# Kernel tuning notes

Hardware: AMD Instinct MI355X
Metric: run time of the kernel (lower is better)

## Reference

```python
"""Hybrid bidirectional encoder layer (DEPTH layers) applied to two request groups with shared weights.

Per layer (sandwich RMSNorm + adaLN shift/scale/gate from the conditioning vector c around every sub-layer):
  1. half-step SwiGLU FFN (residual weight 1/2)
  2. parallel token mixing on one normalised input: ONE combined input projection whose columns are split into
     [MLA q-latent | MLA kv-latent | MLA shared rotary key | RG-LRU x-branch | RG-LRU gelu-gate branch |
      attention merge gate | LRU merge gate]; branch A = multi-head latent attention (bidirectional),
     branch B = centred short conv + bidirectional RG-LRU; each branch projected to D_MODEL, merged by
     per-channel sigmoid gates, then ONE output projection
  3. half-step SwiGLU FFN (residual weight 1/2)
Inputs : x_prompt (BATCH, SEQ, D_MODEL), x_sample (DEC_BATCH, DEC_SEQ, D_MODEL),
         c_prompt (BATCH, D_MODEL), c_sample (DEC_BATCH, D_MODEL), weights stacked over DEPTH.
Outputs: (y_prompt (BATCH, SEQ, D_MODEL), y_sample (DEC_BATCH, DEC_SEQ, D_MODEL)).
"""
import jax, jax.numpy as jnp
from jax import lax

D_MODEL = 1024
BATCH = 16
SEQ = 2048
DEPTH = 1
DEC_BATCH = 16
DEC_SEQ = 4096

N_HEADS = 8
QK_NOPE_DIM = 64
QK_ROPE_DIM = 32
QK_DIM = QK_NOPE_DIM + QK_ROPE_DIM
V_HEAD_DIM = 64
Q_LORA_RANK = 256
KV_LORA_RANK = 128
ATTN_WIDTH = N_HEADS * V_HEAD_DIM
ROPE_THETA = 10000.0
Q_BLOCK = 128
LRU_WIDTH = D_MODEL
LRU_BLOCKS = 8
LRU_BLOCK_DIM = LRU_WIDTH // LRU_BLOCKS
CONV_WIDTH = 4
LRU_C = 8.0
N_DIRECTIONS = 2
D_FF = 2816
FFN_RESIDUAL = 0.5
N_SUBLAYERS = 3
EPS = 1e-6
SPLIT_POINTS = (
    Q_LORA_RANK,
    Q_LORA_RANK + KV_LORA_RANK,
    Q_LORA_RANK + KV_LORA_RANK + QK_ROPE_DIM,
    Q_LORA_RANK + KV_LORA_RANK + QK_ROPE_DIM + LRU_WIDTH,
    Q_LORA_RANK + KV_LORA_RANK + QK_ROPE_DIM + 2 * LRU_WIDTH,
    Q_LORA_RANK + KV_LORA_RANK + QK_ROPE_DIM + 2 * LRU_WIDTH + D_MODEL,
)
COMBINED_WIDTH = Q_LORA_RANK + KV_LORA_RANK + QK_ROPE_DIM + 2 * LRU_WIDTH + 2 * D_MODEL


def rmsnorm(x, g):
    xf = x.astype(jnp.float32)
    y = xf * lax.rsqrt(jnp.mean(xf * xf, axis=-1, keepdims=True) + EPS)
    return (y * g.astype(jnp.float32)).astype(x.dtype)


def rope_tables(seq_len):
    inv = 1.0 / (ROPE_THETA ** (jnp.arange(0, QK_ROPE_DIM, 2, dtype=jnp.float32) / QK_ROPE_DIM))
    ang = jnp.arange(seq_len, dtype=jnp.float32)[:, None] * inv[None, :]
    return jnp.cos(ang), jnp.sin(ang)


def apply_rope(x, cos, sin):
    x1, x2 = jnp.split(x.astype(jnp.float32), 2, axis=-1)
    c = cos[None, :, None, :]
    s = sin[None, :, None, :]
    return jnp.concatenate([x1 * c - x2 * s, x2 * c + x1 * s], axis=-1).astype(x.dtype)


def swiglu(h, w_gu, w_down):
    g, u = jnp.split(h @ w_gu, 2, axis=-1)
    return (jax.nn.silu(g) * u) @ w_down


def bidir_attention(q, k, v):
    b, s = q.shape[0], q.shape[1]
    nb = s // Q_BLOCK
    qb = q.reshape(b, nb, Q_BLOCK, N_HEADS, QK_DIM).transpose(1, 0, 2, 3, 4)
    scale = QK_DIM ** -0.5

    def one_block(qblk):
        sc = jnp.einsum("bqhd,bkhd->bhqk", qblk, k, preferred_element_type=jnp.float32) * scale
        p = jax.nn.softmax(sc, axis=-1)
        return jnp.einsum("bhqk,bkhd->bqhd", p.astype(v.dtype), v)

    o = lax.map(one_block, qb)
    return o.transpose(1, 0, 2, 3, 4).reshape(b, s, ATTN_WIDTH)


def mla_branch(c_q, c_kv, k_rope, cos, sin, g_q_norm, g_kv_norm, w_q_b, w_kv_b, w_attn_o):
    b, s = c_q.shape[0], c_q.shape[1]
    q = (rmsnorm(c_q, g_q_norm) @ w_q_b).reshape(b, s, N_HEADS, QK_DIM)
    q = jnp.concatenate([q[..., :QK_NOPE_DIM], apply_rope(q[..., QK_NOPE_DIM:], cos, sin)], axis=-1)
    kv = (rmsnorm(c_kv, g_kv_norm) @ w_kv_b).reshape(b, s, N_HEADS, QK_NOPE_DIM + V_HEAD_DIM)
    k_nope, v = kv[..., :QK_NOPE_DIM], kv[..., QK_NOPE_DIM:]
    k_r = apply_rope(k_rope[:, :, None, :], cos, sin)
    k = jnp.concatenate([k_nope, jnp.broadcast_to(k_r, (b, s, N_HEADS, QK_ROPE_DIM))], axis=-1)
    return bidir_attention(q, k, v) @ w_attn_o


def centred_depthwise_conv(x, w, bias):
    s = x.shape[1]
    left = (CONV_WIDTH - 1) // 2
    right = CONV_WIDTH - 1 - left
    xp = jnp.pad(x, ((0, 0), (left, right), (0, 0)))
    out = bias + xp[:, 0:s, :] * w[0]
    for j in range(1, CONV_WIDTH):
        out = out + xp[:, j:j + s, :] * w[j]
    return out


def block_diag_linear(x, w, bias):
    b, s = x.shape[0], x.shape[1]
    xb = x.reshape(b, s, LRU_BLOCKS, LRU_BLOCK_DIM)
    return jnp.einsum("bsnd,nde->bsne", xb, w).reshape(b, s, LRU_WIDTH) + bias


def rglru_direction(x, w_a, b_a, w_i, b_i, lam, reverse):
    r = jax.nn.sigmoid(block_diag_linear(x, w_a, b_a).astype(jnp.float32))
    i = jax.nn.sigmoid(block_diag_linear(x, w_i, b_i).astype(jnp.float32))
    log_a = -LRU_C * r * jax.nn.softplus(-lam.astype(jnp.float32))
    a = jnp.exp(log_a)
    u = jnp.sqrt(-jnp.expm1(2.0 * log_a)) * (i * x.astype(jnp.float32))

    def combine(e1, e2):
        a1, b1 = e1
        a2, b2 = e2
        return a1 * a2, a2 * b1 + b2

    _, h = lax.associative_scan(combine, (a, u), axis=1, reverse=reverse)
    return h


def encoder_layer(x, c, cos, sin, w_ada, b_ada, g_pre, g_post, w_ffn1_gu, w_ffn1_down, w_in,
                  g_q_norm, g_kv_norm, w_q_b, w_kv_b, w_attn_o, conv_w, conv_b,
                  lru_w_a, lru_b_a, lru_w_i, lru_b_i, lru_lambda, w_lru_o, w_out,
                  w_ffn2_gu, w_ffn2_down):
    b = x.shape[0]
    mod = (jax.nn.silu(c) @ w_ada + b_ada).reshape(b, N_SUBLAYERS, 3, D_MODEL)
    shift = mod[:, :, 0, None, :]
    scl = mod[:, :, 1, None, :]
    gate = mod[:, :, 2, None, :]

    h = rmsnorm(x, g_pre[0]) * (1.0 + scl[:, 0]) + shift[:, 0]
    f = rmsnorm(swiglu(h, w_ffn1_gu, w_ffn1_down), g_post[0])
    x = x + FFN_RESIDUAL * gate[:, 0] * f

    h = rmsnorm(x, g_pre[1]) * (1.0 + scl[:, 1]) + shift[:, 1]
    z = h @ w_in
    c_q, c_kv, k_rope, x_lru, y_lru, g_att, g_lru = jnp.split(z, SPLIT_POINTS, axis=-1)
    o_att = mla_branch(c_q, c_kv, k_rope, cos, sin, g_q_norm, g_kv_norm, w_q_b, w_kv_b, w_attn_o)
    xc = centred_depthwise_conv(x_lru, conv_w, conv_b)
    h_lru = (rglru_direction(xc, lru_w_a[0], lru_b_a[0], lru_w_i[0], lru_b_i[0], lru_lambda[0], False)
             + rglru_direction(xc, lru_w_a[1], lru_b_a[1], lru_w_i[1], lru_b_i[1], lru_lambda[1], True))
    o_lru = (h_lru.astype(x.dtype) * jax.nn.gelu(y_lru)) @ w_lru_o
    merged = jax.nn.sigmoid(g_att) * o_att + jax.nn.sigmoid(g_lru) * o_lru
    m = rmsnorm(merged @ w_out, g_post[1])
    x = x + gate[:, 1] * m

    h = rmsnorm(x, g_pre[2]) * (1.0 + scl[:, 2]) + shift[:, 2]
    f = rmsnorm(swiglu(h, w_ffn2_gu, w_ffn2_down), g_post[2])
    return x + FFN_RESIDUAL * gate[:, 2] * f


def setup_inputs(seed: int = 0) -> dict:
    key = jax.random.key(seed)
    ks = jax.random.split(key, 32)
    f32 = jnp.float32

    def normal(k, shape, scale):
        return jax.random.normal(k, shape, f32) * scale

    u = jax.random.uniform(ks[24], (DEPTH, N_DIRECTIONS, LRU_WIDTH), f32, minval=0.9, maxval=0.999)
    a_base = u ** (1.0 / LRU_C)
    lru_lambda = jnp.log(a_base) - jnp.log1p(-a_base)
    return {
        "x_prompt": normal(ks[0], (BATCH, SEQ, D_MODEL), 1.0),
        "x_sample": normal(ks[1], (DEC_BATCH, DEC_SEQ, D_MODEL), 1.0),
        "c_prompt": normal(ks[2], (BATCH, D_MODEL), 1.0),
        "c_sample": normal(ks[3], (DEC_BATCH, D_MODEL), 1.0),
        "w_ada": normal(ks[4], (DEPTH, D_MODEL, N_SUBLAYERS * 3 * D_MODEL), 0.5 * D_MODEL ** -0.5),
        "b_ada": normal(ks[5], (DEPTH, N_SUBLAYERS * 3 * D_MODEL), 0.02),
        "g_pre": 1.0 + normal(ks[6], (DEPTH, N_SUBLAYERS, D_MODEL), 0.05),
        "g_post": 1.0 + normal(ks[7], (DEPTH, N_SUBLAYERS, D_MODEL), 0.05),
        "w_ffn1_gu": normal(ks[8], (DEPTH, D_MODEL, 2 * D_FF), D_MODEL ** -0.5),
        "w_ffn1_down": normal(ks[9], (DEPTH, D_FF, D_MODEL), D_FF ** -0.5),
        "w_in": normal(ks[10], (DEPTH, D_MODEL, COMBINED_WIDTH), D_MODEL ** -0.5),
        "g_q_norm": 1.0 + normal(ks[11], (DEPTH, Q_LORA_RANK), 0.05),
        "g_kv_norm": 1.0 + normal(ks[12], (DEPTH, KV_LORA_RANK), 0.05),
        "w_q_b": normal(ks[13], (DEPTH, Q_LORA_RANK, N_HEADS * QK_DIM), Q_LORA_RANK ** -0.5),
        "w_kv_b": normal(ks[14], (DEPTH, KV_LORA_RANK, N_HEADS * (QK_NOPE_DIM + V_HEAD_DIM)), KV_LORA_RANK ** -0.5),
        "w_attn_o": normal(ks[15], (DEPTH, ATTN_WIDTH, D_MODEL), ATTN_WIDTH ** -0.5),
        "conv_w": normal(ks[16], (DEPTH, CONV_WIDTH, LRU_WIDTH), CONV_WIDTH ** -0.5),
        "conv_b": normal(ks[17], (DEPTH, LRU_WIDTH), 0.02),
        "lru_w_a": normal(ks[18], (DEPTH, N_DIRECTIONS, LRU_BLOCKS, LRU_BLOCK_DIM, LRU_BLOCK_DIM), LRU_BLOCK_DIM ** -0.5),
        "lru_b_a": normal(ks[19], (DEPTH, N_DIRECTIONS, LRU_WIDTH), 0.1),
        "lru_w_i": normal(ks[20], (DEPTH, N_DIRECTIONS, LRU_BLOCKS, LRU_BLOCK_DIM, LRU_BLOCK_DIM), LRU_BLOCK_DIM ** -0.5),
        "lru_b_i": normal(ks[21], (DEPTH, N_DIRECTIONS, LRU_WIDTH), 0.1),
        "lru_lambda": lru_lambda,
        "w_lru_o": normal(ks[22], (DEPTH, LRU_WIDTH, D_MODEL), LRU_WIDTH ** -0.5),
        "w_out": normal(ks[23], (DEPTH, D_MODEL, D_MODEL), D_MODEL ** -0.5),
        "w_ffn2_gu": normal(ks[25], (DEPTH, D_MODEL, 2 * D_FF), D_MODEL ** -0.5),
        "w_ffn2_down": normal(ks[26], (DEPTH, D_FF, D_MODEL), D_FF ** -0.5),
    }


def reference(x_prompt, x_sample, c_prompt, c_sample, w_ada, b_ada, g_pre, g_post, w_ffn1_gu,
              w_ffn1_down, w_in, g_q_norm, g_kv_norm, w_q_b, w_kv_b, w_attn_o, conv_w, conv_b,
              lru_w_a, lru_b_a, lru_w_i, lru_b_i, lru_lambda, w_lru_o, w_out, w_ffn2_gu, w_ffn2_down):
    cos_p, sin_p = rope_tables(x_prompt.shape[1])
    cos_s, sin_s = rope_tables(x_sample.shape[1])
    y_prompt = x_prompt
    y_sample = x_sample
    for l in range(DEPTH):
        layer_params = (w_ada[l], b_ada[l], g_pre[l], g_post[l], w_ffn1_gu[l], w_ffn1_down[l], w_in[l],
                        g_q_norm[l], g_kv_norm[l], w_q_b[l], w_kv_b[l], w_attn_o[l], conv_w[l], conv_b[l],
                        lru_w_a[l], lru_b_a[l], lru_w_i[l], lru_b_i[l], lru_lambda[l], w_lru_o[l], w_out[l],
                        w_ffn2_gu[l], w_ffn2_down[l])
        y_prompt = encoder_layer(y_prompt, c_prompt, cos_p, sin_p, *layer_params)
        y_sample = encoder_layer(y_sample, c_sample, cos_s, sin_s, *layer_params)
    return (y_prompt, y_sample)
```

## Files before the change

kernel.hip:

```cpp
#include <hip/hip_runtime.h>
#include <hip/hip_cooperative_groups.h>
#include <cstdio>
#include <cstdint>
namespace cg = cooperative_groups;
#ifndef MK_SP2_ALL
#define MK_SP2_ALL false
#endif

#define LAS __attribute__((address_space(3)))
typedef unsigned short bf16_t;
typedef short bf16x8 __attribute__((ext_vector_type(8)));
typedef short v4i16_t __attribute__((ext_vector_type(4)));
typedef float f32x4 __attribute__((ext_vector_type(4)));
typedef float f32x2 __attribute__((ext_vector_type(2)));
typedef unsigned u32x4 __attribute__((ext_vector_type(4)));
typedef unsigned u32x2 __attribute__((ext_vector_type(2)));

constexpr int D = 1024, DFF = 2816, TP = 32768, TS = 65536, T = TP + TS, SP = 2048, SS = 4096;
constexpr int NQ = 768, NKV = 512;
constexpr float EPS = 1e-6f;
constexpr int NTHREADS = 512, NWAVES = 8;

constexpr size_t KiB = 1024, MiB = 1024 * 1024;
constexpr size_t WS_WGU1 = 0, WS_WDN1 = 11 * MiB, WS_WINA = 16 * MiB + 512 * KiB, WS_WINB = 21 * MiB + 512 * KiB, WS_WQKV = 25 * MiB + 512 * KiB,
// ... 384 lines not shown
    asm volatile("s_waitcnt lgkmcnt(0)" ::: "memory");
}

__device__ __forceinline__ void phase_prep(const Params& p, LAS unsigned char* lds) {
    const int tid = threadIdx.x, lane = tid & 63, wave = tid >> 6;
    const int gw = blockIdx.x * NWAVES + wave, NGW = gridDim.x * NWAVES;
    {
        LAS float* scr = (LAS float*)(lds + wave * 8704);
        int base = 0;
        for (int j = 0; j < NJOBS; ++j) {
            const TJob jb = get_job(p, j); const int n = job_items(jb);
            int first = gw - (base % NGW); if (first < 0) first += NGW;
            for (int i = first; i < n; i += NGW) tr_item(jb, i, scr, lane);
            base += n;
        }
    }
    {
        const int gt = blockIdx.x * NTHREADS + tid;
        if (gt < SS * 16) {
            const int pos = gt >> 4, i = gt & 15;
            double inv = 1.0; for (int q = 0; q < i; ++q) inv *= 0.5623413251903491;
            const float ang = (float)pos * (float)inv;
            const double rev = (double)ang * 0.15915494309189535; const float fr = (float)(rev - rint(rev));
            ((float*)(p.ws + WS_ROPE))[gt] = __builtin_amdgcn_cosf(fr);
            ((float*)(p.ws + WS_ROPE))[SS * 16 + gt] = __builtin_amdgcn_sinf(fr);
        }
    }
    __syncthreads();
    for (int item = blockIdx.x; item < 144; item += gridDim.x) {
        LAS float* sc = (LAS float*)(lds) + wave * (128 * 33);
        for (int i = 0; i < 64; ++i) { const int idx = lane + 64 * i, kl = idx & 127, b = idx >> 7;
            const float cv = (b < 16 ? p.in[2] : p.in[3])[(b & 15) * D + 128 * wave + kl];
            sc[kl * 33 + b] = fsilu(cv); }
        asm volatile("s_waitcnt lgkmcnt(0)" ::: "memory");
        float acc[32];
#pragma unroll
        for (int b = 0; b < 32; ++b) acc[b] = 0.f;
        const float* W = p.in[4] + (size_t)(128 * wave) * 9216 + item * 64 + lane;
        for (int k = 0; k < 128; ++k) { const float wv = W[(size_t)k * 9216];
#pragma unroll
            for (int b = 0; b < 32; ++b) acc[b] += sc[k * 33 + b] * wv; }
        __syncthreads();
        LAS float* red = (LAS float*)(lds);
#pragma unroll
        for (int b = 0; b < 32; ++b) red[(wave * 32 + b) * 64 + lane] = acc[b];
        __syncthreads();
        for (int o = tid; o < 2048; o += NTHREADS) { const int b = o >> 6, col = o & 63; float s = 0.f;
#pragma unroll
            for (int w = 0; w < 8; ++w) s += red[(w * 32 + b) * 64 + col];
            const int j = item * 64 + col;
            ((float*)(p.ws + WS_MOD))[b * 9216 + j] = s + p.in[5][j]; }
        __syncthreads();
    }
}

template <bool HAS_F, bool HAS_H>
__device__ __forceinline__ void phase_rows(const Params& p, int sp, int sn, float resw, bool from_input) {
    const int tid = threadIdx.x, lane = tid & 63, wave = tid >> 6;
    const int gw = blockIdx.x * NWAVES + wave, NGW = gridDim.x * NWAVES;
    const float* mod = (const float*)(p.ws + WS_MOD);
    const bf16_t* F = (const bf16_t*)(p.ws + WS_F);
    bf16_t* H = (bf16_t*)(p.ws + WS_H);
    for (int row = gw; row < T; row += NGW) {
        const int b = row_batch(row);
        const float* xin = !from_input ? p.out + (size_t)row * D : (row < TP ? p.in[0] + (size_t)row * D : p.in[1] + (size_t)(row - TP) * D);
        f32x4 v[4];
#pragma unroll
        for (int j = 0; j < 4; ++j) v[j] = *(const f32x4*)(xin + 4 * lane + 256 * j);
        if (HAS_F) {
            f32x4 f[4]; float ss = 0.f;
#pragma unroll
            for (int j = 0; j < 4; ++j) { const u32x2 w = *(const u32x2*)(F + (size_t)row * D + 4 * lane + 256 * j);
                f[j] = (f32x4){lo_bf(w.x), hi_bf(w.x), lo_bf(w.y), hi_bf(w.y)}; ss += (f[j].x * f[j].x + f[j].y * f[j].y) + (f[j].z * f[j].z + f[j].w * f[j].w); }
            const float rs = 1.0f / sqrtf(wave_sum(ss) * (1.0f / D) + EPS) * resw;
            const float* gate = mod + b * 9216 + sp * 3072 + 2048; const float* gp = p.in[7] + sp * D;
#pragma unroll
            for (int j = 0; j < 4; ++j) { const f32x4 g = *(const f32x4*)(gate + 4 * lane + 256 * j), q = *(const f32x4*)(gp + 4 * lane + 256 * j);
                v[j] = v[j] + g * (f[j] * rs * q);
                *(f32x4*)(p.out + (size_t)row * D + 4 * lane + 256 * j) = v[j]; }
        }
        if (HAS_H) {
            float ss = 0.f;
#pragma unroll
            for (int j = 0; j < 4; ++j) ss += (v[j].x * v[j].x + v[j].y * v[j].y) + (v[j].z * v[j].z + v[j].w * v[j].w);
            const float rs = 1.0f / sqrtf(wave_sum(ss) * (1.0f / D) + EPS);
            const float* sh = mod + b * 9216 + sn * 3072; const float* scl = sh + 1024; const float* gq = p.in[6] + sn * D;
#pragma unroll
            for (int j = 0; j < 4; ++j) { const f32x4 a = *(const f32x4*)(sh + 4 * lane + 256 * j), s = *(const f32x4*)(scl + 4 * lane + 256 * j), q = *(const f32x4*)(gq + 4 * lane + 256 * j);
                const f32x4 h = (v[j] * rs * q) * (s + 1.0f) + a;
                u32x2 w; w.x = pk_bf16(h.x, h.y); w.y = pk_bf16(h.z, h.w);
                *(u32x2*)(H + (size_t)row * D + 4 * lane + 256 * j) = w; }
        }
    }
}

__device__ __forceinline__ void phase_stats(const Params& p) {
    const int tid = threadIdx.x, lane = tid & 63, wave = tid >> 6;
    const int gw = blockIdx.x * NWAVES + wave, NGW = gridDim.x * NWAVES;
    const bf16_t* ZQ = (const bf16_t*)(p.ws + WS_ZQ);
    float* stats = (float*)(p.ws + WS_STATS); bf16_t* KR = (bf16_t*)(p.ws + WS_KR);
    const float* rc = (const float*)(p.ws + WS_ROPE); const float* rsn = rc + SS * 16;
    for (int row = gw; row < T; row += NGW) {
        const u32x4 w = *(const u32x4*)(ZQ + (size_t)row * 512 + 8 * lane);
        float x[8] = {lo_bf(w.x), hi_bf(w.x), lo_bf(w.y), hi_bf(w.y), lo_bf(w.z), hi_bf(w.z), lo_bf(w.w), hi_bf(w.w)};
        float ss = 0.f;
#pragma unroll
        for (int e = 0; e < 8; ++e) ss += x[e] * x[e];
        const float sq = wave_sum(lane < 32 ? ss : 0.f), skv = wave_sum((lane >= 32 && lane < 48) ? ss : 0.f);
        if (lane == 0) { f32x2 st; st.x = 1.0f / sqrtf(sq * (1.0f / 256.0f) + EPS); st.y = 1.0f / sqrtf(skv * (1.0f / 128.0f) + EPS); *(f32x2*)(stats + 2 * row) = st; }
        float y[8];
#pragma unroll
        for (int e = 0; e < 8; ++e) y[e] = __shfl_xor(x[e], 2);
        if (lane >= 48 && lane < 52) {
            const int pos = row_pos(row), i0 = 8 * (lane & 1);
            const f32x4 c0 = *(const f32x4*)(rc + pos * 16 + i0), c1 = *(const f32x4*)(rc + pos * 16 + i0 + 4);
            const f32x4 s0 = *(const f32x4*)(rsn + pos * 16 + i0), s1 = *(const f32x4*)(rsn + pos * 16 + i0 + 4);
            const float c[8] = {c0.x, c0.y, c0.z, c0.w, c1.x, c1.y, c1.z, c1.w}, s[8] = {s0.x, s0.y, s0.z, s0.w, s1.x, s1.y, s1.z, s1.w};
            float o[8];
            const bool first = lane < 50;
#pragma unroll
            for (int e = 0; e < 8; ++e) o[e] = first ? (x[e] * c[e] - y[e] * s[e]) : (x[e] * c[e] + y[e] * s[e]);
            u32x4 ow; ow.x = pk_bf16(o[0], o[1]); ow.y = pk_bf16(o[2], o[3]); ow.z = pk_bf16(o[4], o[5]); ow.w = pk_bf16(o[6], o[7]);
            *(u32x4*)(KR + (size_t)row * 32 + 8 * (lane - 48)) = ow;
        }
    }
}

constexpr int XC_PITCH = 272;
__device__ __forceinline__ void phase_lru(const Params& p, LAS unsigned char* lds) {
    const int tid = threadIdx.x, lane = tid & 63, wave = __builtin_amdgcn_readfirstlane(tid >> 6), g = lane >> 4, lc = lane & 15;
    const bf16_t* XL = (const bf16_t*)(p.ws + WS_XL); bf16_t* GY = (bf16_t*)(p.ws + WS_GY); bf16_t* HF = (bf16_t*)(p.ws + WS_F);
    const bf16_t* WG = (const bf16_t*)(p.ws + WS_WG);
    for (int item = blockIdx.x; item < 256; item += gridDim.x) {
        int gb, n;
        if (item < 128) { gb = 16 + (item >> 3); n = item & 7; } else { gb = (item - 128) >> 3; n = item & 7; }
        const int S = gb < 16 ? SP : SS; const int row0 = gb < 16 ? gb * SP : TP + (gb - 16) * SS;
        const int nch = S >> 6;
        const int tr = tid >> 4, cgp = (tid & 15) * 8, c0 = 128 * n + cgp;
        float cw[4][8], cb[8];
#pragma unroll
        for (int j = 0; j < 4; ++j) { const f32x4 a = *(const f32x4*)(p.in[16] + j * D + c0), b = *(const f32x4*)(p.in[16] + j * D + c0 + 4);
            cw[j][0] = a.x; cw[j][1] = a.y; cw[j][2] = a.z; cw[j][3] = a.w; cw[j][4] = b.x; cw[j][5] = b.y; cw[j][6] = b.z; cw[j][7] = b.w; }
        { const f32x4 a = *(const f32x4*)(p.in[17] + c0), b = *(const f32x4*)(p.in[17] + c0 + 4);
            cb[0] = a.x; cb[1] = a.y; cb[2] = a.z; cb[3] = a.w; cb[4] = b.x; cb[5] = b.y; cb[6] = b.z; cb[7] = b.w; }
        const int ch = 128 * n + 16 * wave + lc;
        for (int d = 0; d < 2; ++d) {
            bf16x8 Ba[4], Bi[4];
            { const bf16_t* wa = WG + (size_t)((d * 8 + n) * 2 + 0) * 16384 + (size_t)(16 * wave + lc) * 128 + 8 * g; const bf16_t* wi = wa + 16384;
#pragma unroll
              for (int ks = 0; ks < 4; ++ks) { Ba[ks] = *(const bf16x8*)(wa + 32 * ks); Bi[ks] = *(const bf16x8*)(wi + 32 * ks); } }
            const float ba = p.in[19][d * D + ch], bi = p.in[21][d * D + ch];
            const float lam = p.in[22][d * D + ch];
            const float c8 = -8.0f * log1pf(expf(-lam));
            float carry = 0.f;
            u32x4 pw[2][4];
#define LRU_PREFETCH(CI) do { const int _cc = d ? (nch - 1 - (CI)) : (CI); _Pragma("unroll") for (int hf = 0; hf < 2; ++hf) _Pragma("unroll") for (int j = 0; j < 4; ++j) { \
                const int tt = _cc * 64 + tr + 32 * hf + j - 1; pw[hf][j] = (tt >= 0 && tt < S) ? *(const u32x4*)(XL + (size_t)(row0 + tt) * D + c0) : (u32x4){0u, 0u, 0u, 0u}; } } while (0)
            LRU_PREFETCH(0);
            for (int ci = 0; ci < nch; ++ci) {
                const int cc = d ? (nch - 1 - ci) : ci, t0 = cc * 64;
                __syncthreads();
#pragma unroll
                for (int hf = 0; hf < 2; ++hf) {
                    const int tl = tr + 32 * hf;
                    float a[8];
#pragma unroll
                    for (int e = 0; e < 8; ++e) a[e] = cb[e];
#pragma unroll
                    for (int j = 0; j < 4; ++j) { const u32x4 w = pw[hf][j];
                        a[0] += cw[j][0] * lo_bf(w.x); a[1] += cw[j][1] * hi_bf(w.x); a[2] += cw[j][2] * lo_bf(w.y); a[3] += cw[j][3] * hi_bf(w.y);
                        a[4] += cw[j][4] * lo_bf(w.z); a[5] += cw[j][5] * hi_bf(w.z); a[6] += cw[j][6] * lo_bf(w.w); a[7] += cw[j][7] * hi_bf(w.w); }
                    u32x4 o; o.x = pk_bf16(a[0], a[1]); o.y = pk_bf16(a[2], a[3]); o.z = pk_bf16(a[4], a[5]); o.w = pk_bf16(a[6], a[7]);
                    *(LAS u32x4*)(lds + tl * XC_PITCH + cgp * 2) = o;
                }
                __syncthreads();
                if (ci + 1 < nch) LRU_PREFETCH(ci + 1);
                float hfv[4][4], gyv[4][4];
                if (d == 1) {
#pragma unroll
                    for (int mt = 0; mt < 4; ++mt)
#pragma unroll
                        for (int j = 0; j < 4; ++j) { const size_t off = (size_t)(row0 + t0 + 16 * mt + 4 * g + j) * D + ch; hfv[mt][j] = bf2f(HF[off]); gyv[mt][j] = bf2f(GY[off]); }
                }
                f32x4 aa[4], ai[4];
#pragma unroll
                for (int mt = 0; mt < 4; ++mt) { aa[mt] = (f32x4){0.f, 0.f, 0.f, 0.f}; ai[mt] = (f32x4){0.f, 0.f, 0.f, 0.f}; }
#pragma unroll
                for (int ks = 0; ks < 4; ++ks)
#pragma unroll
                    for (int mt = 0; mt < 4; ++mt) { const bf16x8 A = *(const LAS bf16x8*)(lds + (16 * mt + lc) * XC_PITCH + (32 * ks + 8 * g) * 2);
                        aa[mt] = __builtin_amdgcn_mfma_f32_16x16x32_bf16(A, Ba[ks], aa[mt], 0, 0, 0);
                        ai[mt] = __builtin_amdgcn_mfma_f32_16x16x32_bf16(A, Bi[ks], ai[mt], 0, 0, 0); }
#pragma unroll
                for (int mt = 0; mt < 4; ++mt)
#pragma unroll
                    for (int j = 0; j < 4; ++j) {
                        const float xcv = bf2f(*(const LAS bf16_t*)(lds + (16 * mt + 4 * g + j) * XC_PITCH + (16 * wave + lc) * 2));
                        const float r = fsigmoid(aa[mt][j] + ba), ig = fsigmoid(ai[mt][j] + bi);
                        const float la = c8 * r;
                        const float av = fexp(la), om = (1.0f - av) * (1.0f + av);
                        aa[mt][j] = av; ai[mt][j] = sqrtf(om) * (ig * xcv);
                    }
                if (d == 0) {
#pragma unroll
                    for (int mt = 0; mt < 4; ++mt) {
                        float P = 1.f, Hh = 0.f, pl[4], hl[4];
#pragma unroll
                        for (int j = 0; j < 4; ++j) { Hh = aa[mt][j] * Hh + ai[mt][j]; P *= aa[mt][j]; hl[j] = Hh; pl[j] = P; }
                        float A = P, Hs = Hh;
                        { const float A1 = __shfl_up(A, 16), H1 = __shfl_up(Hs, 16); if (g >= 1) { Hs = A * H1 + Hs; A = A * A1; } }
                        { const float A2 = __shfl_up(A, 32), H2 = __shfl_up(Hs, 32); if (g >= 2) { Hs = A * H2 + Hs; A = A * A2; } }
                        float Aex = __shfl_up(A, 16), Hex = __shfl_up(Hs, 16); if (g == 0) { Aex = 1.f; Hex = 0.f; }
                        const float cin = Aex * carry + Hex;
                        const float At = __shfl(A, 48 + lc), Ht = __shfl(Hs, 48 + lc);
                        carry = At * carry + Ht;
#pragma unroll
                        for (int j = 0; j < 4; ++j) { const float h = hl[j] + pl[j] * cin;
                            HF[(size_t)(row0 + t0 + 16 * mt + 4 * g + j) * D + ch] = (bf16_t)(pk_bf16(h, 0.f) & 0xffffu); }
                    }
                } else {
#pragma unroll
                    for (int mt = 3; mt >= 0; --mt) {
                        float P = 1.f, Hh = 0.f, pl[4], hl[4];
#pragma unroll
                        for (int j = 3; j >= 0; --j) { Hh = aa[mt][j] * Hh + ai[mt][j]; P *= aa[mt][j]; hl[j] = Hh; pl[j] = P; }
                        float A = P, Hs = Hh;
                        { const float A1 = __shfl_down(A, 16), H1 = __shfl_down(Hs, 16); if (g <= 2) { Hs = A * H1 + Hs; A = A * A1; } }
                        { const float A2 = __shfl_down(A, 32), H2 = __shfl_down(Hs, 32); if (g <= 1) { Hs = A * H2 + Hs; A = A * A2; } }
                        float Aex = __shfl_down(A, 16), Hex = __shfl_down(Hs, 16); if (g == 3) { Aex = 1.f; Hex = 0.f; }
                        const float cin = Aex * carry + Hex;
                        const float At = __shfl(A, lc), Ht = __shfl(Hs, lc);
                        carry = At * carry + Ht;
#pragma unroll
                        for (int j = 0; j < 4; ++j) { const float h = hl[j] + pl[j] * cin;
                            const size_t off = (size_t)(row0 + t0 + 16 * mt + 4 * g + j) * D + ch;
                            const float o = (hfv[mt][j] + h) * gyv[mt][j];
                            GY[off] = (bf16_t)(pk_bf16(o, 0.f) & 0xffffu); }
                    }
                }
            }
        }
        __syncthreads();
    }
}

constexpr int AK_PITCH = 208, AV_PITCH = 160, AK_BYTES = 64 * AK_PITCH, AV_BYTES = 64 * AV_PITCH, ABUF = AK_BYTES + AV_BYTES;
__device__ __forceinline__ void phase_attn(const Params& p, LAS unsigned char* lds) {
    const int tid = threadIdx.x, lane = tid & 63, wave = __builtin_amdgcn_readfirstlane(tid >> 6), g = lane >> 4, lc = lane & 15;
    const bf16_t* Q = (const bf16_t*)(p.ws + WS_F); const bf16_t* KN = (const bf16_t*)(p.ws + WS_XL); const bf16_t* V = KN + (size_t)T * NKV;
    const bf16_t* KR = (const bf16_t*)(p.ws + WS_KR); bf16_t* O = (bf16_t*)(p.ws + WS_ZQ);
    const float csc = 0.10206207261596577f * 1.4426950408889634f;
    const int srow = tid >> 3, sch = tid & 7;
    const int rrow = (tid & 255) >> 2, rch = tid & 3;
    const int vtr = (4 * g + (lc >> 2)) * AV_PITCH + (4 * (lc & 3)) * 2;
    for (int unit = blockIdx.x; unit < 3072; unit += gridDim.x) {
        int gb, h, qt, S, row0;
        if (unit < 2048) { gb = 16 + (unit >> 7); h = (unit & 127) >> 4; qt = unit & 15; S = SS; row0 = TP + (gb - 16) * SS; }
        else { const int u2 = unit - 2048; gb = u2 >> 6; h = (u2 & 63) >> 3; qt = u2 & 7; S = SP; row0 = gb * SP; }
        const int nkt = S >> 6;
        const int qrow = row0 + 256 * qt + 32 * wave;
        bf16x8 qf[2][3];
#pragma unroll
        for (int q2 = 0; q2 < 2; ++q2)
#pragma unroll
            for (int ks = 0; ks < 3; ++ks) qf[q2][ks] = *(const bf16x8*)(Q + (size_t)(qrow + 16 * q2 + lc) * NQ + 96 * h + 32 * ks + 8 * g);
#pragma unroll
        for (int q2 = 0; q2 < 2; ++q2) {
            const int pos = row_pos(qrow + 16 * q2 + lc), i0 = 8 * (g & 1);
            const float* rc = (const float*)(p.ws + WS_ROPE) + pos * 16 + i0; const float* rsn = rc + SS * 16;
            const f32x4 c0 = *(const f32x4*)rc, c1 = *(const f32x4*)(rc + 4), s0 = *(const f32x4*)rsn, s1 = *(const f32x4*)(rsn + 4);
            const float cc[8] = {c0.x, c0.y, c0.z, c0.w, c1.x, c1.y, c1.z, c1.w}, sn[8] = {s0.x, s0.y, s0.z, s0.w, s1.x, s1.y, s1.z, s1.w};
            const u32x4 mine = __builtin_bit_cast(u32x4, qf[q2][2]);
            u32x4 oth; oth.x = __shfl_xor(mine.x, 32); oth.y = __shfl_xor(mine.y, 32); oth.z = __shfl_xor(mine.z, 32); oth.w = __shfl_xor(mine.w, 32);
            const float xm[8] = {lo_bf(mine.x), hi_bf(mine.x), lo_bf(mine.y), hi_bf(mine.y), lo_bf(mine.z), hi_bf(mine.z), lo_bf(mine.w), hi_bf(mine.w)};
            const float xo[8] = {lo_bf(oth.x), hi_bf(oth.x), lo_bf(oth.y), hi_bf(oth.y), lo_bf(oth.z), hi_bf(oth.z), lo_bf(oth.w), hi_bf(oth.w)};
            float o[8];
#pragma unroll
            for (int e = 0; e < 8; ++e) o[e] = g < 2 ? (xm[e] * cc[e] - xo[e] * sn[e]) : (xm[e] * cc[e] + xo[e] * sn[e]);
            u32x4 w; w.x = pk_bf16(o[0], o[1]); w.y = pk_bf16(o[2], o[3]); w.z = pk_bf16(o[4], o[5]); w.w = pk_bf16(o[6], o[7]);
            qf[q2][2] = __builtin_bit_cast(bf16x8, w);
        }
        f32x4 oacc[4][2];
#pragma unroll
        for (int dt = 0; dt < 4; ++dt) { oacc[dt][0] = (f32x4){0.f, 0.f, 0.f, 0.f}; oacc[dt][1] = (f32x4){0.f, 0.f, 0.f, 0.f}; }
        float mrun[2] = {-1e30f, -1e30f}, lrun[2] = {0.f, 0.f};
        u32x4 gk, gr, gv;
        gk = *(const u32x4*)(KN + (size_t)(row0 + srow) * NKV + 64 * h + 8 * sch);
        gv = *(const u32x4*)(V + (size_t)(row0 + srow) * NKV + 64 * h + 8 * sch);
        gr = *(const u32x4*)(KR + (size_t)(row0 + rrow) * 32 + 8 * rch);
        __syncthreads();
        *(LAS u32x4*)(lds + srow * AK_PITCH + sch * 16) = gk;
        *(LAS u32x4*)(lds + AK_BYTES + srow * AV_PITCH + sch * 16) = gv;
        if (tid < 256) *(LAS u32x4*)(lds + rrow * AK_PITCH + 128 + rch * 16) = gr;
        __syncthreads();
        for (int kt = 0; kt < nkt; ++kt) {
            LAS unsigned char* kb = lds + (kt & 1) * ABUF; LAS unsigned char* vb = kb + AK_BYTES;
            LAS unsigned char* nb = lds + ((kt + 1) & 1) * ABUF;
            const bool more = kt + 1 < nkt;
            if (more) { const int kr0 = row0 + 64 * (kt + 1);
                gk = *(const u32x4*)(KN + (size_t)(kr0 + srow) * NKV + 64 * h + 8 * sch);
                gv = *(const u32x4*)(V + (size_t)(kr0 + srow) * NKV + 64 * h + 8 * sch);
                gr = *(const u32x4*)(KR + (size_t)(kr0 + rrow) * 32 + 8 * rch); }
            f32x4 sacc[4][2];
#pragma unroll
            for (int k4 = 0; k4 < 4; ++k4) { sacc[k4][0] = (f32x4){0.f, 0.f, 0.f, 0.f}; sacc[k4][1] = (f32x4){0.f, 0.f, 0.f, 0.f}; }
#pragma unroll
            for (int ks = 0; ks < 3; ++ks)
#pragma unroll
                for (int k4 = 0; k4 < 4; ++k4) { const bf16x8 kf = *(const LAS bf16x8*)(kb + (16 * k4 + lc) * AK_PITCH + (32 * ks + 8 * g) * 2);
                    sacc[k4][0] = __builtin_amdgcn_mfma_f32_16x16x32_bf16(kf, qf[0][ks], sacc[k4][0], 0, 0, 0);
                    sacc[k4][1] = __builtin_amdgcn_mfma_f32_16x16x32_bf16(kf, qf[1][ks], sacc[k4][1], 0, 0, 0); }
            bf16x8 pf[2][2];
#pragma unroll
            for (int q2 = 0; q2 < 2; ++q2) {
                float mx = sacc[0][q2][0];
#pragma unroll
                for (int k4 = 0; k4 < 4; ++k4)
#pragma unroll
                    for (int j = 0; j < 4; ++j) mx = fmaxf(mx, sacc[k4][q2][j]);
                mx = fmaxf(mx, __shfl_xor(mx, 16)); mx = fmaxf(mx, __shfl_xor(mx, 32));
                const float mnew = fmaxf(mrun[q2], mx * csc);
                const float alpha = __builtin_amdgcn_exp2f(mrun[q2] - mnew);
                mrun[q2] = mnew;
                float ps = 0.f; float pv[4][4];
#pragma unroll
                for (int k4 = 0; k4 < 4; ++k4)
#pragma unroll
                    for (int j = 0; j < 4; ++j) { const float e = __builtin_amdgcn_exp2f(sacc[k4][q2][j] * csc - mnew); pv[k4][j] = e; ps += e; }
                lrun[q2] = lrun[q2] * alpha + ps;
#pragma unroll
                for (int dt = 0; dt < 4; ++dt) oacc[dt][q2] *= alpha;
#pragma unroll
                for (int kk = 0; kk < 2; ++kk) {
                    u32x4 w; w.x = pk_bf16(pv[2 * kk][0], pv[2 * kk][1]); w.y = pk_bf16(pv[2 * kk][2], pv[2 * kk][3]);
                    w.z = pk_bf16(pv[2 * kk + 1][0], pv[2 * kk + 1][1]); w.w = pk_bf16(pv[2 * kk + 1][2], pv[2 * kk + 1][3]);
                    pf[q2][kk] = __builtin_bit_cast(bf16x8, w);
                }
            }
#pragma unroll
            for (int kk = 0; kk < 2; ++kk)
#pragma unroll
                for (int dt = 0; dt < 4; ++dt) {
                    const v4i16_t lo = __builtin_amdgcn_ds_read_tr16_b64_v4i16((LAS v4i16_t*)(vb + vtr + (32 * kk) * AV_PITCH + 32 * dt));
                    const v4i16_t hi = __builtin_amdgcn_ds_read_tr16_b64_v4i16((LAS v4i16_t*)(vb + vtr + (32 * kk + 16) * AV_PITCH + 32 * dt));
                    const bf16x8 vf = {lo[0], lo[1], lo[2], lo[3], hi[0], hi[1], hi[2], hi[3]};
                    oacc[dt][0] = __builtin_amdgcn_mfma_f32_16x16x32_bf16(vf, pf[0][kk], oacc[dt][0], 0, 0, 0);
                    oacc[dt][1] = __builtin_amdgcn_mfma_f32_16x16x32_bf16(vf, pf[1][kk], oacc[dt][1], 0, 0, 0);
                }
            if (more) {
                *(LAS u32x4*)(nb + srow * AK_PITCH + sch * 16) = gk;
                *(LAS u32x4*)(nb + AK_BYTES + srow * AV_PITCH + sch * 16) = gv;
                if (tid < 256) *(LAS u32x4*)(nb + rrow * AK_PITCH + 128 + rch * 16) = gr;
            }
            __syncthreads();
        }
#pragma unroll
        for (int q2 = 0; q2 < 2; ++q2) {
            float l = lrun[q2]; l += __shfl_xor(l, 16); l += __shfl_xor(l, 32);
            const float inv = 1.0f / l;
#pragma unroll
            for (int dt = 0; dt < 4; ++dt) { const f32x4 o = oacc[dt][q2] * inv;
                u32x2 w; w.x = pk_bf16(o[0], o[1]); w.y = pk_bf16(o[2], o[3]);
                *(u32x2*)(O + (size_t)(qrow + 16 * q2 + lc) * 512 + 64 * h + 16 * dt + 4 * g) = w; }
        }
    }
    __syncthreads();
}

#define XB_TMO      128
#define XB_XCNT(j)  (256  + 64 * (j))
#define XB_XSUB(j)  (1280 + 64 * (j))
#define XB_XGEN(j)  (2304 + 64 * (j))
#define XB_TOP      3328
#define XB_TOPGEN   3392
#define XCD_BAR_WORDS 3456
#define XB_SPIN_CAP (1u << 18)

__device__ __forceinline__ unsigned xb_ld(unsigned* p)              { return __hip_atomic_load(p, __ATOMIC_RELAXED, __HIP_MEMORY_SCOPE_AGENT); }
__device__ __forceinline__ unsigned xb_add(unsigned* p, unsigned v) { return __hip_atomic_fetch_add(p, v, __ATOMIC_RELAXED, __HIP_MEMORY_SCOPE_AGENT); }
__device__ __forceinline__ unsigned xb_xcc_id() { return (unsigned)__builtin_amdgcn_s_getreg((3 << 11) | 20) & 0xFu; }
#define XB_SPIN(cond, bar) do { unsigned _sp = 0; while (cond) { __builtin_amdgcn_s_sleep(1); \
    if ((++_sp & 255u) == 0u) { if (xb_ld(&(bar)[XB_TMO])) break; if (_sp > XB_SPIN_CAP) { atomicAdd(&(bar)[XB_TMO], 1u); break; } } } } while (0)

struct XcdBarrier {
    unsigned* bar; unsigned x;
    volatile LAS unsigned* st;
};

__device__ __forceinline__ XcdBarrier xcd_barrier_post(unsigned* bar, volatile LAS unsigned* st) {
    XcdBarrier b; b.bar = bar; b.x = xb_xcc_id(); b.st = st;
    if (threadIdx.x == 0) (void)xb_add(&bar[XB_XCNT(b.x)], 1u);
    return b;
}
__device__ __forceinline__ void xcd_barrier_complete(unsigned* bar, unsigned x, unsigned& nloc, unsigned& nx) {
    const unsigned G = gridDim.x * gridDim.y * gridDim.z;
    unsigned sum, cnt, mine, sp = 0u;
    for (;;) {
        sum = 0u; cnt = 0u; mine = 0u;
#pragma unroll
        for (unsigned j = 0; j < 16; ++j) { const unsigned c = xb_ld(&bar[XB_XCNT(j)]); sum += c; cnt += (c > 0u) ? 1u : 0u; mine = (j == x) ? c : mine; }
        if (sum == G) break;
        __builtin_amdgcn_s_sleep(1);
        if ((++sp & 255u) == 0u) { if (xb_ld(&bar[XB_TMO])) break; if (sp > XB_SPIN_CAP) { atomicAdd(&bar[XB_TMO], 1u); break; } }
    }
    nloc = mine > 0u ? mine : 1u; nx = cnt > 0u ? cnt : 1u;
}

__device__ __forceinline__ void xcd_barrier(const XcdBarrier& b) {
    asm volatile("s_waitcnt vmcnt(0)" ::: "memory");
    __syncthreads();
    if (threadIdx.x == 0) {
        unsigned* bar = b.bar;
        __builtin_amdgcn_s_waitcnt(0);
        unsigned nloc = b.st[0], nx = b.st[1];
        if (nloc == 0u) { xcd_barrier_complete(bar, b.x, nloc, nx); b.st[0] = nloc; b.st[1] = nx; }
        const unsigned old = xb_add(&bar[XB_XSUB(b.x)], 1u);
        const unsigned gen = old / nloc;
        if (old + 1u == (gen + 1u) * nloc) {
            __builtin_amdgcn_fence(__ATOMIC_RELEASE, "agent");
            asm volatile("s_waitcnt vmcnt(0)" ::: "memory");
            const unsigned og = xb_add(&bar[XB_TOP], 1u);
            const unsigned tg = og / nx;
            if (og + 1u == (tg + 1u) * nx) xb_add(&bar[XB_TOPGEN], 1u);
            else XB_SPIN(xb_ld(&bar[XB_TOPGEN]) == tg, bar);
            __builtin_amdgcn_fence(__ATOMIC_ACQUIRE, "agent");
            xb_add(&bar[XB_XGEN(b.x)], 1u);
            asm volatile("s_waitcnt vmcnt(0)" ::: "memory");
        } else {
            XB_SPIN(xb_ld(&bar[XB_XGEN(b.x)]) == gen, bar);
            __builtin_amdgcn_fence(__ATOMIC_ACQUIRE, "agent");
            asm volatile("s_waitcnt vmcnt(0)" ::: "memory");
        }
    }
    __syncthreads();
}


constexpr int NPHASES = 16;
__global__ void __launch_bounds__(NTHREADS, 2) mega_fwd(Params p) {
    extern __shared__ __attribute__((aligned(16))) unsigned char lds_raw[];
    LAS unsigned char* lds = (LAS unsigned char*)lds_raw;
    cg::grid_group grid = cg::this_grid();
    unsigned char* ws = p.ws;
    const int G = gridDim.x, bid = blockIdx.x;
    bf16_t* Hb = (bf16_t*)(ws + WS_H); bf16_t* Fb = (bf16_t*)(ws + WS_F); bf16_t* ACT = (bf16_t*)(ws + WS_ACT);
    bf16_t* ZQ = (bf16_t*)(ws + WS_ZQ); bf16_t* XL = (bf16_t*)(ws + WS_XL); bf16_t* GY = (bf16_t*)(ws + WS_GY);
#ifndef TESTPH
#define TESTPH -1
#endif
#define IN(k) ((TESTPH < 0 || (k) == TESTPH) && p.ph_lo <= (k) && (k) < p.ph_hi)
#define SEAM0() do { if (IN(0) && IN(1)) { __builtin_amdgcn_fence(__ATOMIC_RELEASE, "agent"); asm volatile("s_waitcnt vmcnt(0) lgkmcnt(0)" ::: "memory"); \
        grid.sync(); __builtin_amdgcn_fence(__ATOMIC_ACQUIRE, "agent"); asm volatile("s_waitcnt vmcnt(0) lgkmcnt(0)" ::: "memory"); \
        xb = xcd_barrier_post((unsigned*)(p.ws + WS_XBAR), xbst); } } while (0)
#define SEAM(k) do { if (IN(k) && IN((k) + 1)) xcd_barrier(xb); } while (0)
    volatile LAS unsigned* xbst = (volatile LAS unsigned*)(lds + LDS_BYTES - 16);
    if (threadIdx.x < 4) xbst[threadIdx.x] = 0u;
    __syncthreads();
    XcdBarrier xb; xb.bar = (unsigned*)(p.ws + WS_XBAR); xb.x = 0; xb.st = xbst;
    if (IN(0)) { if (bid == 0) { unsigned* xw = (unsigned*)(p.ws + WS_XBAR); for (int i = threadIdx.x; i < XCD_BAR_WORDS; i += NTHREADS) xw[i] = 0u; }
        phase_prep(p, lds); }
    SEAM0();
    if (IN(1)) phase_rows<false, true>(p, 0, 0, 0.f, true);
    SEAM(1);
#define FFN_PHASES(ffn, pb) do { \
        if (IN(pb)) { \
            pg8::Gemm g{Hb, (const bf16_t*)(ws + ((ffn) ? WS_WGU2 : WS_WGU1)), D, D}; pg8::StaticOrder S; S.init(T, 2 * DFF, G, bid); \
            pg8::EpiSwiglu E{ACT, DFF}; \
            GEMM_PHASE(pg8::EpiSwiglu, lds, g, S, E); \
        } \
        SEAM(pb); \
        if (IN((pb) + 1)) { \
            pg8::Gemm g{ACT, (const bf16_t*)(ws + ((ffn) ? WS_WDN2 : WS_WDN1)), DFF, DFF}; pg8::StaticOrder S; S.init(T, D, G, bid); \
            pg8::EpiAct<0> E{Fb, D, 0}; \
            GEMM_PHASE(pg8::EpiAct<0>, lds, g, S, E); \
        } \
        SEAM((pb) + 1); } while (0)
    FFN_PHASES(0, 2);
        if (IN(4)) phase_rows<true, true>(p, 0, 1, 0.5f, true);
        SEAM(4);
        if (IN(5)) {
            pg8::Gemm g{Hb, (const bf16_t*)(ws + WS_WINA), D, D}; pg8::StaticOrder S; S.init(T, 2560, G, bid);
            pg8::EpiWinA E{ZQ, XL, GY};
            GEMM_PHASE(pg8::EpiWinA, lds, g, S, E);
        }
        SEAM(5);
        if (IN(6)) { phase_stats(p); phase_lru(p, lds); }
        SEAM(6);
        if (IN(7)) {
            pg8::Gemm g{ZQ, (const bf16_t*)(ws + WS_WQKV), 512, 384}; pg8::StaticOrder S; S.init(T, 1792, G, bid);
            pg8::EpiQKV E{Fb, XL, (const float*)(ws + WS_STATS)};
            GEMM_PHASE2(pg8::EpiQKV, lds, g, S, E);
        }
        SEAM(7);
        if (IN(8)) phase_attn(p, lds);
        SEAM(8);
        if (IN(9)) {
            pg8::Gemm g{Hb, (const bf16_t*)(ws + WS_WINB), D, D}; pg8::StaticOrder S; S.init(T, 2048, G, bid);
            pg8::EpiWinB E{Fb, XL};
            GEMM_PHASE(pg8::EpiWinB, lds, g, S, E);
        }
        SEAM(9);
        if (IN(10)) {
            { pg8::Gemm g{ZQ, (const bf16_t*)(ws + WS_WAO), 512, 512}; pg8::StaticOrder S; S.init(T, D, G, bid);
              pg8::EpiGate<false> E{Fb, nullptr, Fb};
              GEMM_PHASE(pg8::EpiGate<false>, lds, g, S, E); }
            { pg8::Gemm g{GY, (const bf16_t*)(ws + WS_WLO), D, D}; pg8::StaticOrder S; S.init(T, D, G, bid);
              pg8::EpiGate<true> E{XL, Fb, XL};
// ... 45 lines not shown
```

Baseline: 7.873 ms.

## Software-pipeline attention QK^T one tile ahead and use bpermute in LRU scan

The attention inner loop now computes the QK^T scores for tile kt+1 while the softmax and PV for tile kt run, loading K two tiles ahead and V one tile ahead. Scheduling barriers interleave the MFMAs with VALU work. The goal is to hide the softmax latency behind matrix work. The LRU scan swaps shuffles for ds_bpermute with precomputed addresses and uses the hardware sqrt intrinsic. These changes raise register pressure and make the buffer indexing more involved.

```diff
diff --git a/kernel.hip b/kernel.hip
--- a/kernel.hip
+++ b/kernel.hip
@@ -560,6 +560,8 @@
             const float ba = p.in[19][d * D + ch], bi = p.in[21][d * D + ch];
             const float lam = p.in[22][d * D + ch];
             const float c8 = -8.0f * log1pf(expf(-lam));
+#define BPERM(addr, v) __builtin_bit_cast(float, __builtin_amdgcn_ds_bpermute((addr), __builtin_bit_cast(int, (v))))
+            const int bp16 = ((d ? lane + 16 : lane - 16) & 63) << 2, bp32 = ((d ? lane + 32 : lane - 32) & 63) << 2, bpend = (d ? lc : 48 + lc) << 2;
             float carry = 0.f;
             u32x4 pw[2][4];
 #define LRU_PREFETCH(CI) do { const int _cc = d ? (nch - 1 - (CI)) : (CI); _Pragma("unroll") for (int hf = 0; hf < 2; ++hf) _Pragma("unroll") for (int j = 0; j < 4; ++j) { \
@@ -607,7 +609,7 @@
                         const float r = fsigmoid(aa[mt][j] + ba), ig = fsigmoid(ai[mt][j] + bi);
                         const float la = c8 * r;
                         const float av = fexp(la), om = (1.0f - av) * (1.0f + av);
-                        aa[mt][j] = av; ai[mt][j] = sqrtf(om) * (ig * xcv);
+                        aa[mt][j] = av; ai[mt][j] = __builtin_amdgcn_sqrtf(om) * (ig * xcv);
                     }
                 if (d == 0) {
 #pragma unroll
@@ -616,11 +618,11 @@
 #pragma unroll
                         for (int j = 0; j < 4; ++j) { Hh = aa[mt][j] * Hh + ai[mt][j]; P *= aa[mt][j]; hl[j] = Hh; pl[j] = P; }
                         float A = P, Hs = Hh;
-                        { const float A1 = __shfl_up(A, 16), H1 = __shfl_up(Hs, 16); if (g >= 1) { Hs = A * H1 + Hs; A = A * A1; } }
-                        { const float A2 = __shfl_up(A, 32), H2 = __shfl_up(Hs, 32); if (g >= 2) { Hs = A * H2 + Hs; A = A * A2; } }
-                        float Aex = __shfl_up(A, 16), Hex = __shfl_up(Hs, 16); if (g == 0) { Aex = 1.f; Hex = 0.f; }
+                        { const float A1 = BPERM(bp16, A), H1 = BPERM(bp16, Hs); if (g >= 1) { Hs = A * H1 + Hs; A = A * A1; } }
+                        { const float A2 = BPERM(bp32, A), H2 = BPERM(bp32, Hs); if (g >= 2) { Hs = A * H2 + Hs; A = A * A2; } }
+                        float Aex = BPERM(bp16, A), Hex = BPERM(bp16, Hs); if (g == 0) { Aex = 1.f; Hex = 0.f; }
                         const float cin = Aex * carry + Hex;
-                        const float At = __shfl(A, 48 + lc), Ht = __shfl(Hs, 48 + lc);
+                        const float At = BPERM(bpend, A), Ht = BPERM(bpend, Hs);
                         carry = At * carry + Ht;
 #pragma unroll
                         for (int j = 0; j < 4; ++j) { const float h = hl[j] + pl[j] * cin;
@@ -633,11 +635,11 @@
 #pragma unroll
                         for (int j = 3; j >= 0; --j) { Hh = aa[mt][j] * Hh + ai[mt][j]; P *= aa[mt][j]; hl[j] = Hh; pl[j] = P; }
                         float A = P, Hs = Hh;
-                        { const float A1 = __shfl_down(A, 16), H1 = __shfl_down(Hs, 16); if (g <= 2) { Hs = A * H1 + Hs; A = A * A1; } }
-                        { const float A2 = __shfl_down(A, 32), H2 = __shfl_down(Hs, 32); if (g <= 1) { Hs = A * H2 + Hs; A = A * A2; } }
-                        float Aex = __shfl_down(A, 16), Hex = __shfl_down(Hs, 16); if (g == 3) { Aex = 1.f; Hex = 0.f; }
+                        { const float A1 = BPERM(bp16, A), H1 = BPERM(bp16, Hs); if (g <= 2) { Hs = A * H1 + Hs; A = A * A1; } }
+                        { const float A2 = BPERM(bp32, A), H2 = BPERM(bp32, Hs); if (g <= 1) { Hs = A * H2 + Hs; A = A * A2; } }
+                        float Aex = BPERM(bp16, A), Hex = BPERM(bp16, Hs); if (g == 3) { Aex = 1.f; Hex = 0.f; }
                         const float cin = Aex * carry + Hex;
-                        const float At = __shfl(A, lc), Ht = __shfl(Hs, lc);
+                        const float At = BPERM(bpend, A), Ht = BPERM(bpend, Hs);
                         carry = At * carry + Ht;
 #pragma unroll
                         for (int j = 0; j < 4; ++j) { const float h = hl[j] + pl[j] * cin;
@@ -700,32 +702,45 @@
         *(LAS u32x4*)(lds + srow * AK_PITCH + sch * 16) = gk;
         *(LAS u32x4*)(lds + AK_BYTES + srow * AV_PITCH + sch * 16) = gv;
         if (tid < 256) *(LAS u32x4*)(lds + rrow * AK_PITCH + 128 + rch * 16) = gr;
+        gk = *(const u32x4*)(KN + (size_t)(row0 + 64 + srow) * NKV + 64 * h + 8 * sch);
+        gr = *(const u32x4*)(KR + (size_t)(row0 + 64 + rrow) * 32 + 8 * rch);
+        *(LAS u32x4*)(lds + ABUF + srow * AK_PITCH + sch * 16) = gk;
+        if (tid < 256) *(LAS u32x4*)(lds + ABUF + rrow * AK_PITCH + 128 + rch * 16) = gr;
         __syncthreads();
+        f32x4 sc[4][2];
+#pragma unroll
+        for (int k4 = 0; k4 < 4; ++k4) { sc[k4][0] = (f32x4){0.f, 0.f, 0.f, 0.f}; sc[k4][1] = (f32x4){0.f, 0.f, 0.f, 0.f}; }
+#pragma unroll
+        for (int ks = 0; ks < 3; ++ks)
+#pragma unroll
+            for (int k4 = 0; k4 < 4; ++k4) { const bf16x8 kf = *(const LAS bf16x8*)(lds + (16 * k4 + lc) * AK_PITCH + (32 * ks + 8 * g) * 2);
+                sc[k4][0] = __builtin_amdgcn_mfma_f32_16x16x32_bf16(kf, qf[0][ks], sc[k4][0], 0, 0, 0);
+                sc[k4][1] = __builtin_amdgcn_mfma_f32_16x16x32_bf16(kf, qf[1][ks], sc[k4][1], 0, 0, 0); }
         for (int kt = 0; kt < nkt; ++kt) {
-            LAS unsigned char* kb = lds + (kt & 1) * ABUF; LAS unsigned char* vb = kb + AK_BYTES;
-            LAS unsigned char* nb = lds + ((kt + 1) & 1) * ABUF;
-            const bool more = kt + 1 < nkt;
-            if (more) { const int kr0 = row0 + 64 * (kt + 1);
+            LAS unsigned char* kn = lds + ((kt + 1) & 1) * ABUF;
+            LAS unsigned char* vb = lds + (kt & 1) * ABUF + AK_BYTES;
+            const bool k2 = kt + 2 < nkt, v1 = kt + 1 < nkt;
+            if (k2) { const int kr0 = row0 + 64 * (kt + 2);
                 gk = *(const u32x4*)(KN + (size_t)(kr0 + srow) * NKV + 64 * h + 8 * sch);
-                gv = *(const u32x4*)(V + (size_t)(kr0 + srow) * NKV + 64 * h + 8 * sch);
                 gr = *(const u32x4*)(KR + (size_t)(kr0 + rrow) * 32 + 8 * rch); }
-            f32x4 sacc[4][2];
-#pragma unroll
-            for (int k4 = 0; k4 < 4; ++k4) { sacc[k4][0] = (f32x4){0.f, 0.f, 0.f, 0.f}; sacc[k4][1] = (f32x4){0.f, 0.f, 0.f, 0.f}; }
+            if (v1) gv = *(const u32x4*)(V + (size_t)(row0 + 64 * (kt + 1) + srow) * NKV + 64 * h + 8 * sch);
+            f32x4 sn[4][2];
+#pragma unroll
+            for (int k4 = 0; k4 < 4; ++k4) { sn[k4][0] = (f32x4){0.f, 0.f, 0.f, 0.f}; sn[k4][1] = (f32x4){0.f, 0.f, 0.f, 0.f}; }
 #pragma unroll
             for (int ks = 0; ks < 3; ++ks)
 #pragma unroll
-                for (int k4 = 0; k4 < 4; ++k4) { const bf16x8 kf = *(const LAS bf16x8*)(kb + (16 * k4 + lc) * AK_PITCH + (32 * ks + 8 * g) * 2);
-                    sacc[k4][0] = __builtin_amdgcn_mfma_f32_16x16x32_bf16(kf, qf[0][ks], sacc[k4][0], 0, 0, 0);
-                    sacc[k4][1] = __builtin_amdgcn_mfma_f32_16x16x32_bf16(kf, qf[1][ks], sacc[k4][1], 0, 0, 0); }
+                for (int k4 = 0; k4 < 4; ++k4) { const bf16x8 kf = *(const LAS bf16x8*)(kn + (16 * k4 + lc) * AK_PITCH + (32 * ks + 8 * g) * 2);
+                    sn[k4][0] = __builtin_amdgcn_mfma_f32_16x16x32_bf16(kf, qf[0][ks], sn[k4][0], 0, 0, 0);
+                    sn[k4][1] = __builtin_amdgcn_mfma_f32_16x16x32_bf16(kf, qf[1][ks], sn[k4][1], 0, 0, 0); }
             bf16x8 pf[2][2];
 #pragma unroll
             for (int q2 = 0; q2 < 2; ++q2) {
-                float mx = sacc[0][q2][0];
+                float mx = sc[0][q2][0];
 #pragma unroll
                 for (int k4 = 0; k4 < 4; ++k4)
 #pragma unroll
-                    for (int j = 0; j < 4; ++j) mx = fmaxf(mx, sacc[k4][q2][j]);
+                    for (int j = 0; j < 4; ++j) mx = fmaxf(mx, sc[k4][q2][j]);
                 mx = fmaxf(mx, __shfl_xor(mx, 16)); mx = fmaxf(mx, __shfl_xor(mx, 32));
                 const float mnew = fmaxf(mrun[q2], mx * csc);
                 const float alpha = __builtin_amdgcn_exp2f(mrun[q2] - mnew);
@@ -734,7 +749,7 @@
 #pragma unroll
                 for (int k4 = 0; k4 < 4; ++k4)
 #pragma unroll
-                    for (int j = 0; j < 4; ++j) { const float e = __builtin_amdgcn_exp2f(sacc[k4][q2][j] * csc - mnew); pv[k4][j] = e; ps += e; }
+                    for (int j = 0; j < 4; ++j) { const float e = __builtin_amdgcn_exp2f(sc[k4][q2][j] * csc - mnew); pv[k4][j] = e; ps += e; }
                 lrun[q2] = lrun[q2] * alpha + ps;
 #pragma unroll
                 for (int dt = 0; dt < 4; ++dt) oacc[dt][q2] *= alpha;
@@ -745,6 +760,8 @@
                     pf[q2][kk] = __builtin_bit_cast(bf16x8, w);
                 }
             }
+#pragma unroll
+            for (int i = 0; i < 24; ++i) { __builtin_amdgcn_sched_group_barrier(0x008, 1, 0); __builtin_amdgcn_sched_group_barrier(0x002, 10, 0); }
 #pragma unroll
             for (int kk = 0; kk < 2; ++kk)
 #pragma unroll
@@ -755,12 +772,13 @@
                     oacc[dt][0] = __builtin_amdgcn_mfma_f32_16x16x32_bf16(vf, pf[0][kk], oacc[dt][0], 0, 0, 0);
                     oacc[dt][1] = __builtin_amdgcn_mfma_f32_16x16x32_bf16(vf, pf[1][kk], oacc[dt][1], 0, 0, 0);
                 }
-            if (more) {
-                *(LAS u32x4*)(nb + srow * AK_PITCH + sch * 16) = gk;
-                *(LAS u32x4*)(nb + AK_BYTES + srow * AV_PITCH + sch * 16) = gv;
-                if (tid < 256) *(LAS u32x4*)(nb + rrow * AK_PITCH + 128 + rch * 16) = gr;
-            }
+            if (k2) { LAS unsigned char* kw = lds + (kt & 1) * ABUF;
+                *(LAS u32x4*)(kw + srow * AK_PITCH + sch * 16) = gk;
+                if (tid < 256) *(LAS u32x4*)(kw + rrow * AK_PITCH + 128 + rch * 16) = gr; }
+            if (v1) *(LAS u32x4*)(lds + ((kt + 1) & 1) * ABUF + AK_BYTES + srow * AV_PITCH + sch * 16) = gv;
             __syncthreads();
+#pragma unroll
+            for (int k4 = 0; k4 < 4; ++k4) { sc[k4][0] = sn[k4][0]; sc[k4][1] = sn[k4][1]; }
         }
 #pragma unroll
         for (int q2 = 0; q2 < 2; ++q2) {
```

New measurement: 7.735 ms. Within noise of the previous version (-1.7%).
